# Performance work log

Measured on AMD Instinct MI355X. Metric: run time of the kernel, lower is better.

The kernel has to match this reference:

```python
import math
import jax
import jax.numpy as jnp
from jax import lax

D_MODEL = 1024
BATCH = 8
SEQ = 2048
DEPTH = 2

N_BRANCH = 4
MIX_W = D_MODEL // 2
RMS_EPS = 1e-6
HG_DK = 128
HG_HEADS = MIX_W // HG_DK
HG_DV = MIX_W // HG_HEADS
HG_CHUNK = 64
HG_TINY = 1e-30
RW_HEAD = 64
RW_HEADS = MIX_W // RW_HEAD
RW_DECAY_LORA = 64
RW_A_LORA = 64
RW_V_LORA = 32
RW_G_LORA = 128
RW_LN_EPS = 64e-5
S5_GROUP = 16
S5_GROUPS = MIX_W // S5_GROUP
S5_STATE = 64
MB_HEADDIM = 64
MB_HEADS = MIX_W // MB_HEADDIM
MB_GROUPS = 2
MB_STATE = 128
MB_CONV = 4
MB_CHUNK = 128
FF_HIDDEN = -(-8 * D_MODEL // (3 * 256)) * 256
GATE_COLS = N_BRANCH * D_MODEL
HG_COLS = 4 * MIX_W
RW_COLS = 3 * MIX_W + RW_DECAY_LORA + RW_A_LORA + RW_G_LORA
S5_COLS = MIX_W
MB_XBC = MIX_W + 2 * MB_GROUPS * MB_STATE
MB_COLS = MIX_W + MB_XBC + MB_HEADS
IN_COLS = GATE_COLS + HG_COLS + RW_COLS + S5_COLS + MB_COLS


def rmsnorm(x, w):
    xf = x.astype(jnp.float32)
    y = xf * lax.rsqrt(jnp.mean(xf * xf, axis=-1, keepdims=True) + RMS_EPS)
    return (y * w.astype(jnp.float32)).astype(x.dtype)


def causal_shift(z):
    return jnp.pad(z, ((0, 0), (1, 0), (0, 0)))[:, :-1]


def segsum_exp(a):
    T = a.shape[-1]
    rep = jnp.broadcast_to(a[..., :, None], a.shape + (T,))
    strict = jnp.tril(jnp.ones((T, T), dtype=bool), -1)
    cs = jnp.cumsum(jnp.where(strict, rep, 0.0), axis=-2)
    return jnp.where(jnp.tril(jnp.ones((T, T), dtype=bool)), jnp.exp(cs), 0.0)


def hgrn2_mixer(z, lower_bound, norm_w):
    bsz, seq, _ = z.shape
    nc = seq // HG_CHUNK
    q, f, i, g = jnp.split(z.astype(jnp.float32), 4, axis=-1)
    lb = lower_bound.astype(jnp.float32)
    q = jax.nn.silu(q)
    log_f = jnp.log(jnp.maximum(lb + (1.0 - lb) * jax.nn.sigmoid(f), HG_TINY))
    k = (1.0 - lb) * jax.nn.sigmoid(-f)

    def to_chunks(t):
        return t.reshape(bsz, nc, HG_CHUNK, HG_HEADS, -1).transpose(1, 0, 3, 2, 4)

    causal = jnp.tril(jnp.ones((HG_CHUNK, HG_CHUNK), dtype=bool))[None, None, :, :, None]

    def chunk_step(state, inp):
        qc, kc, vc, lfc = inp
        b = jnp.cumsum(lfc, axis=2)
        diff = b[:, :, :, None, :] - b[:, :, None, :, :]
        decay = jnp.where(causal, jnp.exp(jnp.where(causal, diff, 0.0)), 0.0)
        att = jnp.sum(qc[:, :, :, None, :] * kc[:, :, None, :, :] * decay, axis=-1)
        o = jnp.einsum('bhts,bhsv->bhtv', att, vc) + jnp.einsum('bhtk,bhkv->bhtv', qc * jnp.exp(b), state)
        b_last = b[:, :, -1:, :]
        state = (jnp.exp(b_last[:, :, 0, :])[..., None] * state
                 + jnp.einsum('bhsk,bhsv->bhkv', kc * jnp.exp(b_last - b), vc))
        return state, o

    state0 = jnp.zeros((bsz, HG_HEADS, HG_DK, HG_DV), jnp.float32)
    _, o = lax.scan(chunk_step, state0, (to_chunks(q), to_chunks(k), to_chunks(i), to_chunks(log_f)))
    o = o.transpose(1, 0, 3, 2, 4).reshape(bsz, seq, HG_HEADS, HG_DV)
    o = rmsnorm(o, norm_w.reshape(HG_HEADS, HG_DV)).reshape(bsz, seq, MIX_W)
    return (o * jax.nn.silu(g)).astype(z.dtype)


def rwkv7_recurrence(r, w, k, v, a, b):
    bsz, _, h, n = r.shape

    def step(state, inp):
        r_t, w_t, k_t, v_t, a_t, b_t = inp
        sa = jnp.einsum('bhvk,bhk->bhv', state, a_t)
        state = (state * w_t[:, :, None, :] + sa[..., None] * b_t[:, :, None, :]
                 + v_t[..., None] * k_t[:, :, None, :])
        return state, jnp.einsum('bhvk,bhk->bhv', state, r_t)

    xs = (jnp.moveaxis(r, 1, 0), jnp.moveaxis(w, 1, 0), jnp.moveaxis(k, 1, 0),
          jnp.moveaxis(v, 1, 0), jnp.moveaxis(a, 1, 0), jnp.moveaxis(b, 1, 0))
    _, y = lax.scan(step, jnp.zeros((bsz, h, n, n), jnp.float32), xs)
    return jnp.moveaxis(y, 0, 1)


def rwkv7_mixer(z, v_first, vres, mu, w0, w2, a0, a2, g2, k_k, k_a, r_k, ln_w, ln_b):
    bsz, seq, _ = z.shape
    zf = z.astype(jnp.float32)
    zs = zf + (causal_shift(zf) - zf) * mu
    r, k, v, xw, xa, xg = jnp.split(
        zs, [MIX_W, 2 * MIX_W, 3 * MIX_W, 3 * MIX_W + RW_DECAY_LORA,
             3 * MIX_W + RW_DECAY_LORA + RW_A_LORA], axis=-1)
    w_log = -jax.nn.softplus(-(w0 + jnp.tanh(xw) @ w2)) - 0.5
    decay = jnp.exp(-jnp.exp(w_log))
    if vres is None:
        v_first = v
    else:
        v0, v1, v2 = vres
        v = v + (v_first - v) * jax.nn.sigmoid(v0 + (v @ v1) @ v2)
    a = jax.nn.sigmoid(a0 + xa @ a2)
    g = jax.nn.sigmoid(xg) @ g2

    def heads(t):
        return t.reshape(bsz, seq, RW_HEADS, RW_HEAD)

    kk = heads(k * k_k)
    kk = kk / jnp.maximum(jnp.sqrt(jnp.sum(kk * kk, axis=-1, keepdims=True)), 1e-12)
    k = heads(k * (1.0 + (a - 1.0) * k_a))
    r, vh, ah = heads(r), heads(v), heads(a)
    y = rwkv7_recurrence(r, heads(decay), k, vh, -kk, kk * ah)
    mean = jnp.mean(y, axis=-1, keepdims=True)
    var = jnp.mean(jnp.square(y - mean), axis=-1, keepdims=True)
    y = ((y - mean) * lax.rsqrt(var + RW_LN_EPS) * ln_w.reshape(RW_HEADS, RW_HEAD)
         + ln_b.reshape(RW_HEADS, RW_HEAD))
    y = y + jnp.sum(r * k * r_k, axis=-1, keepdims=True) * vh
    y = y.reshape(bsz, seq, MIX_W) * g
    return y.astype(z.dtype), v_first


def complex_affine_combine(e1, e2):
    a1r, a1i, b1r, b1i = e1
    a2r, a2i, b2r, b2i = e2
    return (a2r * a1r - a2i * a1i, a2r * a1i + a2i * a1r,
            a2r * b1r - a2i * b1i + b2r, a2r * b1i + a2i * b1r + b2i)


def s5_mixer(z, a_re, a_im, b_re, b_im, c_re, c_im, d_skip, log_dt, w_glu, b_glu):
    bsz, seq, _ = z.shape
    u = z.astype(jnp.float32)
    ug = u.reshape(bsz, seq, S5_GROUPS, S5_GROUP)
    dt = jnp.exp(log_dt)[:, None]
    mag = jnp.exp(dt * a_re)
    lam_re, lam_im = mag * jnp.cos(dt * a_im), mag * jnp.sin(dt * a_im)
    den = a_re * a_re + a_im * a_im
    coef_re = ((lam_re - 1.0) * a_re + lam_im * a_im) / den
    coef_im = (lam_im * a_re - (lam_re - 1.0) * a_im) / den
    bb_re = coef_re[..., None] * b_re - coef_im[..., None] * b_im
    bb_im = coef_re[..., None] * b_im + coef_im[..., None] * b_re
    bu_re = jnp.einsum('bsgc,gnc->bsgn', ug, bb_re)
    bu_im = jnp.einsum('bsgc,gnc->bsgn', ug, bb_im)
    elems = (jnp.broadcast_to(lam_re, bu_re.shape), jnp.broadcast_to(lam_im, bu_re.shape), bu_re, bu_im)
    _, _, h_re, h_im = lax.associative_scan(complex_affine_combine, elems, axis=1)
    y = jnp.einsum('bsgn,gcn->bsgc', h_re, c_re) - jnp.einsum('bsgn,gcn->bsgc', h_im, c_im)
    y = y.reshape(bsz, seq, MIX_W) + d_skip * u
    y = jax.nn.gelu(y)
    y = y * jax.nn.sigmoid(y @ w_glu + b_glu)
    return y.astype(z.dtype)


def ssd_chunked(x, a, b, c):
    bsz, seq, h, p = x.shape
    nc = seq // MB_CHUNK
    x = x.reshape(bsz, nc, MB_CHUNK, h, p)
    b = b.reshape(bsz, nc, MB_CHUNK, h, -1)
    c = c.reshape(bsz, nc, MB_CHUNK, h, -1)
    a = a.reshape(bsz, nc, MB_CHUNK, h).transpose(0, 3, 1, 2)
    a_cum = jnp.cumsum(a, axis=-1)
    scores = jnp.einsum('bclhn,bcshn->bhcls', c, b) * segsum_exp(a)
    y_diag = jnp.einsum('bhcls,bcshp->bclhp', scores, x)
    decay_states = jnp.exp(a_cum[..., -1:] - a_cum)
    states = jnp.einsum('bclhn,bhcl,bclhp->bchpn', b, decay_states, x)
    states = jnp.concatenate([jnp.zeros_like(states[:, :1]), states], axis=1)
    decay_chunk = segsum_exp(jnp.pad(a_cum[..., -1], ((0, 0), (0, 0), (1, 0))))
    states = jnp.einsum('bhzc,bchpn->bzhpn', decay_chunk, states)[:, :-1]
    y_off = jnp.einsum('bclhn,bchpn,bhcl->bclhp', c, states, jnp.exp(a_cum))
    return (y_diag + y_off).reshape(bsz, seq, h, p)


def mamba2_mixer(z, conv_w, conv_b, dt_bias, a_log, d_skip, norm_w):
    bsz, seq, _ = z.shape
    zf = z.astype(jnp.float32)
    gate, xbc, dt_raw = jnp.split(zf, [MIX_W, MIX_W + MB_XBC], axis=-1)
    xp = jnp.pad(xbc, ((0, 0), (MB_CONV - 1, 0), (0, 0)))
    conv = conv_b
    for j in range(MB_CONV):
        conv = conv + xp[:, j:j + seq] * conv_w[j]
    xbc = jax.nn.silu(conv)
    xs, bm, cm = jnp.split(xbc, [MIX_W, MIX_W + MB_GROUPS * MB_STATE], axis=-1)
    rep = MB_HEADS // MB_GROUPS
    bm = jnp.repeat(bm.reshape(bsz, seq, MB_GROUPS, MB_STATE), rep, axis=2)
    cm = jnp.repeat(cm.reshape(bsz, seq, MB_GROUPS, MB_STATE), rep, axis=2)
    xs = xs.reshape(bsz, seq, MB_HEADS, MB_HEADDIM)
    dt = jax.nn.softplus(dt_raw + dt_bias)
    a = -jnp.exp(a_log.astype(jnp.float32))
    y = ssd_chunked(xs * dt[..., None], a * dt, bm, cm) + d_skip[:, None] * xs
    y = rmsnorm(y.reshape(bsz, seq, MIX_W) * jax.nn.silu(gate), norm_w)
    return y.astype(z.dtype)


def swiglu(h, w_in, w_out):
    gate, up = jnp.split(h @ w_in, 2, axis=-1)
    return (jax.nn.silu(gate) * up) @ w_out


def setup_inputs(seed: int = 0) -> dict:
    key = jax.random.key(seed)
    keys = jax.random.split(key, 48)
    counter = [0]

    def nk():
        counter[0] += 1
        return keys[counter[0] - 1]

    def nrm(shape, scale):
        return scale * jax.random.normal(nk(), shape, jnp.float32)

    def unif(shape, lo, hi):
        return jax.random.uniform(nk(), shape, jnp.float32, lo, hi)

    L = DEPTH
    Lv = DEPTH - 1
# ... rest of the reference not shown
```

## Files before the change

kernel.hip:

```cpp
#include <hip/hip_runtime.h>
#include <hip/hip_cooperative_groups.h>
#include <cstdio>
#include <cstdint>
namespace cg = cooperative_groups;

#ifndef COOP
#define COOP 1
#endif

#define LAS __attribute__((address_space(3)))
typedef unsigned short bf16_t;
typedef __attribute__((ext_vector_type(8))) short bf16x8;
typedef __attribute__((ext_vector_type(4))) float f32x4;
typedef __attribute__((ext_vector_type(4))) unsigned u32x4;

constexpr int T_TOK = 16384, SEQ = 2048, DM = 1024;
constexpr int IN_COLS = 9992, NZ = 5896, ZS = 5904;
constexpr int ZHG = 0, ZRW = 2048, ZS5 = 3840, ZMB = 4352;
constexpr int FFH = 2816;
constexpr int NPH_LAYER = 10, NPHASES = 21;

constexpr size_t OFF_WTIN   = 0;
constexpr size_t OFF_WTGATE = OFF_WTIN + (size_t)5896 * 1024 * 2;
constexpr size_t OFF_WTBR   = OFF_WTGATE + (size_t)4096 * 1024 * 2;
constexpr size_t OFF_WTOUT  = OFF_WTBR + (size_t)4 * 1024 * 512 * 2;
constexpr size_t OFF_WTF1   = OFF_WTOUT + (size_t)1024 * 1024 * 2;
constexpr size_t OFF_WTF2   = OFF_WTF1 + (size_t)5632 * 1024 * 2;
constexpr size_t OFF_WTGLU  = OFF_WTF2 + (size_t)1024 * 2816 * 2;
constexpr size_t OFF_U      = OFF_WTGLU + (size_t)512 * 512 * 2;
constexpr size_t OFF_Z      = OFF_U + (size_t)T_TOK * 1024 * 2;
constexpr size_t OFF_VF     = OFF_Z + (size_t)T_TOK * ZS * 2;
constexpr size_t OFF_BAR    = OFF_VF + (size_t)T_TOK * 512 * 2;
constexpr size_t OFF_WTGATE_B = OFF_BAR + 16384;
constexpr size_t OFF_WB_B     = OFF_WTGATE_B + (size_t)4096 * 1024 * 2;
constexpr size_t OFF_LORA     = OFF_WB_B + (OFF_U - OFF_WTBR);
constexpr size_t LORA_STRIDE  = 524288;
constexpr size_t LO_G2 = 0, LO_W2 = 131072, LO_A2 = 196608, LO_V1 = 262144, LO_V2 = 294912;
constexpr size_t WS_NEED      = OFF_LORA + 2 * LORA_STRIDE;
constexpr size_t DELTA_GATE   = OFF_WTGATE_B - OFF_WTGATE;
constexpr size_t DELTA_WB     = OFF_WB_B - OFF_WTBR;
#define WOFF_GATE(l) (OFF_WTGATE + (size_t)(l) * DELTA_GATE)
#define WOFF(off, l) ((off) + (size_t)(l) * DELTA_WB)

struct Params {
  const float* in[41];
  float* out;
  char* ws;
};

enum { I_X = 0, I_NORM_MIX, I_W_IN, I_W_BRANCH, I_W_OUT, I_NORM_FFN, I_W_FFN_IN, I_W_FFN_OUT, I_NORM_FINAL,
       I_HG_LB, I_HG_NW, I_RW_MU, I_RW_W0, I_RW_W2, I_RW_A0, I_RW_A2, I_RW_G2, I_RW_KK, I_RW_KA, I_RW_RK,
       I_RW_LNW, I_RW_LNB, I_RW_V0, I_RW_V1, I_RW_V2, I_S5_ARE, I_S5_AIM, I_S5_BRE, I_S5_BIM, I_S5_CRE,
       I_S5_CIM, I_S5_D, I_S5_LOGDT, I_S5_WGLU, I_S5_BGLU, I_MB_CONVW, I_MB_CONVB, I_MB_DTB, I_MB_ALOG,
       I_MB_D, I_MB_NW };

__device__ __forceinline__ float bf2f(bf16_t v) { return __uint_as_float(((unsigned)v) << 16); }
typedef __attribute__((ext_vector_type(2))) __bf16 bf16x2_t;
__device__ __forceinline__ unsigned pack2(float a, float b) {
  bf16x2_t v;
  v[0] = (__bf16)a;
  v[1] = (__bf16)b;
  return __builtin_bit_cast(unsigned, v);
}
__device__ __forceinline__ bf16_t f2bf(float f) { return (bf16_t)(pack2(f, 0.f) & 0xffffu); }
__device__ __forceinline__ void store_pair_bf16(bf16_t* p_sub0, const int lane, uint2 a, uint2 b, const bool ok = true) {
  auto rx = __builtin_amdgcn_permlane16_swap(a.x, b.x, false, false);
  auto ry = __builtin_amdgcn_permlane16_swap(a.y, b.y, false, false);
  const int off = ((lane >> 4) & 1) * 16 + (lane >> 5) * 8;
  if (ok) *reinterpret_cast<uint4*>(p_sub0 + off) = uint4{(unsigned)rx[0], (unsigned)ry[0], (unsigned)rx[1], (unsigned)ry[1]};
}
__device__ __forceinline__ float sigmoidf_(float x) { return 1.f / (1.f + __expf(-x)); }
__device__ __forceinline__ float siluf_(float x) { return x / (1.f + __expf(-x)); }
__device__ __forceinline__ float softplusf_(float x) { return x > 20.f ? x : log1pf(__expf(x)); }
__device__ __forceinline__ float gelu_tanh(float x) {
  float u = 0.7978845608028654f * (x + 0.044715f * x * x * x);
  return 0.5f * x * (1.f + tanhf(u));
}
__device__ __forceinline__ float frcp(float x) { return __builtin_amdgcn_rcpf(x); }
__device__ __forceinline__ float fsigmoid(float x) { return frcp(1.f + __expf(-x)); }
__device__ __forceinline__ float fsilu(float x) { return x * frcp(1.f + __expf(-x)); }
__device__ __forceinline__ float fsoftplus(float x) { return x > 20.f ? x : __logf(1.f + __expf(x)); }
__device__ __forceinline__ float ftanh(float x) {
  float e = __expf(2.f * fminf(fmaxf(x, -15.f), 15.f));
  return (e - 1.f) * frcp(e + 1.f);
}
__device__ __forceinline__ float fgelu(float x) {
  float u = 0.7978845608028654f * (x + 0.044715f * x * x * x);
  return 0.5f * x * (1.f + ftanh(u));
}

__device__ __forceinline__ float quad_sum(float x) {
  x += __builtin_bit_cast(float, __builtin_amdgcn_update_dpp(0, __builtin_bit_cast(int, x), 0xB1, 0xF, 0xF, true));
  x += __builtin_bit_cast(float, __builtin_amdgcn_update_dpp(0, __builtin_bit_cast(int, x), 0x4E, 0xF, 0xF, true));
  return x;
}
__device__ __forceinline__ float oct_sum(float x) {
  x = quad_sum(x);
  x += __builtin_bit_cast(float, __builtin_amdgcn_update_dpp(0, __builtin_bit_cast(int, x), 0x141, 0xF, 0xF, true));
  return x;
}
__device__ __forceinline__ float sum16(float x) {
  x += __shfl_xor(x, 1); x += __shfl_xor(x, 2); x += __shfl_xor(x, 4); x += __shfl_xor(x, 8);
  return x;
}
__device__ __forceinline__ float sum64(float x) {
  x = sum16(x); x += __shfl_xor(x, 16); x += __shfl_xor(x, 32);
  return x;
}

__device__ __forceinline__ int opaque_tid() {
  int t = threadIdx.x;
  asm volatile("" : "+v"(t));
  return t;
}

template <int BN>
__device__ __forceinline__ void gemm_mainloop(f32x4 (&acc)[4][BN / 32], const bf16_t* A, int lda, int m0,
                                              const bf16_t* Bt, int ldb, int n0, int nmax, int K, char* smem, const int tid) {
  const int lane = tid & 63, wid = tid >> 6, wm = wid >> 1, wn = wid & 1;
  const int q = tid & 7, r0 = tid >> 3;
  unsigned offA[4], offB[BN / 32];
#pragma unroll
  for (int i = 0; i < 4; ++i) offA[i] = ((unsigned)(m0 + r0 + 32 * i) * (unsigned)lda + (unsigned)q * 8u) * 2u;
#pragma unroll
  for (int i = 0; i < BN / 32; ++i) {
    int row = n0 + r0 + 32 * i;
    row = row < nmax ? row : nmax;
    offB[i] = ((unsigned)row * (unsigned)ldb + (unsigned)q * 8u) * 2u;
  }
  const unsigned sto = (unsigned)r0 * 128u + (unsigned)((q ^ ((r0 >> 1) & 7)) << 4);
  unsigned aoff[4], boff[BN / 32];
#pragma unroll
  for (int mi = 0; mi < 4; ++mi) {
    int row = wm * 64 + mi * 16 + (lane & 15);
    aoff[mi] = (unsigned)row * 128u + (unsigned)(((lane >> 4) ^ ((row >> 1) & 7)) << 4);
  }
#pragma unroll
  for (int ni = 0; ni < BN / 32; ++ni) {
    int row = wn * (BN / 2) + ni * 16 + (lane & 15);
    boff[ni] = (unsigned)row * 128u + (unsigned)(((lane >> 4) ^ ((row >> 1) & 7)) << 4);
  }
  const char* Ab = reinterpret_cast<const char*>(A);
  const char* Bb = reinterpret_cast<const char*>(Bt);
  const int nk = K >> 6;
  constexpr bool WIDE = (BN == 128);
  u32x4 Ra0, Ra1, Ra2, Ra3, Rb0, Rb1, Rb2, Rb3;
  u32x4 Qa0, Qa1, Qa2, Qa3, Qb0, Qb1, Qb2, Qb3;
#define GLOAD(P, TILE)                                                         \
  {                                                                            \
    const char* Ak_ = Ab + (size_t)(TILE) * 128;                               \
    const char* Bk_ = Bb + (size_t)(TILE) * 128;                               \
    P##a0 = *reinterpret_cast<const u32x4*>(Ak_ + offA[0]);                    \
    P##a1 = *reinterpret_cast<const u32x4*>(Ak_ + offA[1]);                    \
    P##a2 = *reinterpret_cast<const u32x4*>(Ak_ + offA[2]);                    \
    P##a3 = *reinterpret_cast<const u32x4*>(Ak_ + offA[3]);                    \
    P##b0 = *reinterpret_cast<const u32x4*>(Bk_ + offB[0]);                    \
    P##b1 = *reinterpret_cast<const u32x4*>(Bk_ + offB[1]);                    \
    if (WIDE) {                                                                \
      P##b2 = *reinterpret_cast<const u32x4*>(Bk_ + offB[BN / 32 - 2]);        \
      P##b3 = *reinterpret_cast<const u32x4*>(Bk_ + offB[BN / 32 - 1]);        \
    }                                                                          \
  }
#define SSTORE(P, BUF)                                                         \
  {                                                                            \
    char* ad_ = smem + (BUF) * 16384 + sto;                                    \
    char* bd_ = smem + 32768 + (BUF) * (BN * 128) + sto;                       \
    *reinterpret_cast<u32x4*>(ad_) = P##a0;                                    \
    *reinterpret_cast<u32x4*>(ad_ + 4096) = P##a1;                             \
    *reinterpret_cast<u32x4*>(ad_ + 8192) = P##a2;                             \
    *reinterpret_cast<u32x4*>(ad_ + 12288) = P##a3;                            \
    *reinterpret_cast<u32x4*>(bd_) = P##b0;                                    \
    *reinterpret_cast<u32x4*>(bd_ + 4096) = P##b1;                             \
    if (WIDE) {                                                                \
      *reinterpret_cast<u32x4*>(bd_ + 8192) = P##b2;                           \
      *reinterpret_cast<u32x4*>(bd_ + 12288) = P##b3;                          \
    }                                                                          \
  }
#define COMPUTE(BUF)                                                           \
  {                                                                            \
    const char* a_s = smem + (BUF) * 16384;                                    \
    const char* b_s = smem + 32768 + (BUF) * (BN * 128);                       \
    _Pragma("unroll") for (int ks = 0; ks < 2; ++ks) {                         \
      bf16x8 af[4], bfr[BN / 32];                                              \
      _Pragma("unroll") for (int mi = 0; mi < 4; ++mi)                         \
          af[mi] = *reinterpret_cast<const bf16x8*>(a_s + (aoff[mi] ^ (ks * 64)));       \
      _Pragma("unroll") for (int ni = 0; ni < BN / 32; ++ni)                   \
          bfr[ni] = *reinterpret_cast<const bf16x8*>(b_s + (boff[ni] ^ (ks * 64)));      \
      _Pragma("unroll") for (int mi = 0; mi < 4; ++mi)                         \
        _Pragma("unroll") for (int ni = 0; ni < BN / 32; ++ni)                 \
          acc[mi][ni] = __builtin_amdgcn_mfma_f32_16x16x32_bf16(bfr[ni], af[mi], acc[mi][ni], 0, 0, 0); \
    }                                                                          \
  }
  if constexpr (WIDE && false) {
    GLOAD(R, 0);
    SSTORE(R, 0);
    GLOAD(R, 1);
    if (nk > 2) GLOAD(Q, 2);
    __syncthreads();
#pragma unroll 1
    for (int kt = 0; kt < nk; kt += 2) {
      __builtin_amdgcn_sched_barrier(0);
      COMPUTE(0);
      __builtin_amdgcn_sched_barrier(0);
      SSTORE(R, 1);
      if (kt + 3 < nk) GLOAD(R, kt + 3);
      __syncthreads();
      __builtin_amdgcn_sched_barrier(0);
      COMPUTE(1);
      __builtin_amdgcn_sched_barrier(0);
      if (kt + 2 < nk) SSTORE(Q, 0);
      if (kt + 4 < nk) GLOAD(Q, kt + 4);
      __syncthreads();
    }
  } else {
    GLOAD(R, 0);
    SSTORE(R, 0);
    __syncthreads();
#pragma unroll 1
    for (int kt = 0; kt < nk; ++kt) {
      const int buf = kt & 1;
      const bool more = (kt + 1 < nk);
      if (more) GLOAD(R, kt + 1);
      __builtin_amdgcn_sched_barrier(0);
      COMPUTE(buf);
      __builtin_amdgcn_sched_barrier(0);
      if (more) SSTORE(R, buf ^ 1);
      __syncthreads();
    }
  }
#undef GLOAD
#undef SSTORE
#undef COMPUTE
}

template <int BN>
__device__ __forceinline__ void zero_acc(f32x4 (&acc)[4][BN / 32]) {
#pragma unroll
  for (int mi = 0; mi < 4; ++mi)
#pragma unroll
    for (int ni = 0; ni < BN / 32; ++ni) acc[mi][ni] = f32x4{0.f, 0.f, 0.f, 0.f};
}

#define RAW_BARRIER() do { asm volatile("s_waitcnt lgkmcnt(0)" ::: "memory"); __builtin_amdgcn_s_barrier(); } while (0)
template <int MROWS>
__device__ __forceinline__ void gemm_mainloop_glds(f32x4 (&acc)[MROWS / 32][4], const bf16_t* A, int lda, int m0, const bf16_t* Bt,
                                                   int ldb, int n0, int nmax, int K, char* smem, const int tid) {
  constexpr int NA = MROWS / 64;
  constexpr int NMI = MROWS / 32;
  constexpr int STAGE = (MROWS + 128) * 64;
  constexpr int BOFF = MROWS * 64;
  const int lane = tid & 63, wid = tid >> 6, wm = wid >> 1, wn = wid & 1;
  unsigned gA[NA], gB[2];
#pragma unroll
  for (int i = 0; i < NA; ++i) {
    const int row = (wid * NA + i) * 16 + (lane >> 2);
// ... 365 lines not shown
          const bf16x8 a = *reinterpret_cast<const bf16x8*>(sZv + (lane & 15) * 1040 + k0 * 2);
          const bf16x8 b = *reinterpret_cast<const bf16x8*>(v1t + (size_t)(ntile * 16 + (lane & 15)) * 512 + k0);
          tacc = __builtin_amdgcn_mfma_f32_16x16x32_bf16(a, b, tacc, 0, 0, 0);
        }
#pragma unroll
        for (int jj = 0; jj < 4; ++jj)
          sTmpF[(kh * 16 + (lane >> 4) * 4 + jj) * 32 + ntile * 16 + (lane & 15)] = tacc[jj];
      }
      __syncthreads();
      for (int e = tid; e < 512; e += 256) {
        int tok = e >> 5, r = e & 31;
        *reinterpret_cast<bf16_t*>(sTmp + tok * 80 + r * 2) = f2bf(sTmpF[tok * 32 + r] + sTmpF[(16 + tok) * 32 + r]);
      }
      __syncthreads();
      lora_mfma<32>(sTmp, 80, (const bf16_t*)(lo + LO_V2), acc, tid);
      const float* v0 = p.in[I_RW_V0] + (size_t)(l - 1) * 512;
#pragma unroll
      for (int i = 0; i < 8; ++i) {
        const int ch = (w * 8 + i) * 16 + (lane & 15);
        const float b0 = v0[ch];
#pragma unroll
        for (int jj = 0; jj < 4; ++jj) {
          const int tok = (lane >> 4) * 4 + jj;
          const float zv = bf2f(*reinterpret_cast<const bf16_t*>(sZv + tok * 1040 + ch * 2));
          const size_t idx = (size_t)(row0 + tok) * 512 + ch;
          const float vf = bf2f(VF[idx]);
          VF[idx] = f2bf(zv + (vf - zv) * fsigmoid(b0 + acc[i][jj]));
        }
      }
    }
    __syncthreads();
  }
}

__device__ void hg_scan(const Params& p, int l, int task, char* smem) {
  const int b = task >> 3, h = (task >> 1) & 3, vg = task & 1;
  float* sFg = reinterpret_cast<float*>(smem);
  float* sQs = sFg + 16 * 128;
  float* sO = sQs + 16 * 128;
  float* sVv = sO + 4 * 16 * 64;
  const int tid = opaque_tid(), w = tid >> 6, lane = tid & 63;
  bf16_t* Z = (bf16_t*)(p.ws + OFF_Z) + (size_t)b * SEQ * ZS;
  const int ks = tid & 127;
  float lb = 0.f;
  if (l > 0) {
    float x0 = p.in[I_HG_LB][h * 128 + ks], x1 = p.in[I_HG_LB][512 + h * 128 + ks];
    float m = fmaxf(x0, x1), e0 = expf(x0 - m), e1 = expf(x1 - m);
    lb = e1 / (e0 + e1);
  }
  float s[32];
#pragma unroll
  for (int j = 0; j < 32; ++j) s[j] = 0.f;
  const int vcol = ZHG + 1024 + h * 128 + vg * 64;
  const int qcol = ZHG + h * 128 + ks;
  bf16_t rq0, rq1, rq2, rq3, rq4, rq5, rq6, rq7, rf0, rf1, rf2, rf3, rf4, rf5, rf6, rf7, rv0, rv1, rv2, rv3;
#define HG_LOAD(T0)                                                                                \
  {                                                                                                \
    const bf16_t* zb = Z + (size_t)((T0) + (tid >> 7)) * ZS + qcol;                                \
    rq0 = zb[0]; rf0 = zb[512]; zb += 2 * ZS; rq1 = zb[0]; rf1 = zb[512]; zb += 2 * ZS;            \
    rq2 = zb[0]; rf2 = zb[512]; zb += 2 * ZS; rq3 = zb[0]; rf3 = zb[512]; zb += 2 * ZS;            \
    rq4 = zb[0]; rf4 = zb[512]; zb += 2 * ZS; rq5 = zb[0]; rf5 = zb[512]; zb += 2 * ZS;            \
    rq6 = zb[0]; rf6 = zb[512]; zb += 2 * ZS; rq7 = zb[0]; rf7 = zb[512];                          \
    const bf16_t* zv = Z + (size_t)((T0) + w) * ZS + vcol + lane;                                  \
    rv0 = zv[0]; rv1 = zv[4 * ZS]; rv2 = zv[8 * ZS]; rv3 = zv[12 * ZS];                            \
  }
#define HG_PUT1(I, RQ, RF)                                                                         \
  {                                                                                                \
    int t = (tid >> 7) + 2 * (I);                                                                  \
    sFg[t * 128 + ks] = fmaxf(lb + (1.f - lb) * fsigmoid(bf2f(RF)), 1e-30f);                       \
    sQs[t * 128 + ks] = fsilu(bf2f(RQ));                                                           \
  }
#define HG_PROCESS()                                                                               \
  {                                                                                                \
    HG_PUT1(0, rq0, rf0) HG_PUT1(1, rq1, rf1) HG_PUT1(2, rq2, rf2) HG_PUT1(3, rq3, rf3)            \
    HG_PUT1(4, rq4, rf4) HG_PUT1(5, rq5, rf5) HG_PUT1(6, rq6, rf6) HG_PUT1(7, rq7, rf7)            \
    sVv[(w)*64 + lane] = bf2f(rv0); sVv[(w + 4) * 64 + lane] = bf2f(rv1);                          \
    sVv[(w + 8) * 64 + lane] = bf2f(rv2); sVv[(w + 12) * 64 + lane] = bf2f(rv3);                   \
  }
  HG_LOAD(0);
  HG_PROCESS();
  __syncthreads();
  constexpr int NCH = SEQ / 16;
#pragma unroll 1
  for (int c = 0; c < NCH; ++c) {
    const int t0 = c * 16;
    const int tn = (c + 1 < NCH) ? t0 + 16 : t0;
    HG_LOAD(tn);
    __builtin_amdgcn_sched_barrier(0);
#pragma unroll 2
    for (int t = 0; t < 16; ++t) {
      const float v = sVv[t * 64 + lane];
      const float opv = (lane < 32) ? sFg[t * 128 + w * 32 + lane] : sQs[t * 128 + w * 32 + (lane - 32)];
      const int opi = __builtin_bit_cast(int, opv);
      float o = 0.f;
#pragma unroll
      for (int j = 0; j < 32; ++j) {
        const float fg = __builtin_bit_cast(float, __builtin_amdgcn_readlane(opi, j));
        const float qq = __builtin_bit_cast(float, __builtin_amdgcn_readlane(opi, 32 + j));
        const float kv = fmaf(-fg, v, v);
        s[j] = fmaf(s[j], fg, kv);
        o = fmaf(qq, s[j], o);
      }
      sO[(w * 16 + t) * 64 + lane] = o;
    }
    __builtin_amdgcn_sched_barrier(0);
    __syncthreads();
    {
      int t = tid >> 4, v4 = (tid & 15) * 4;
      float4 a = *reinterpret_cast<const float4*>(sO + (0 * 16 + t) * 64 + v4);
      float4 bq = *reinterpret_cast<const float4*>(sO + (1 * 16 + t) * 64 + v4);
      float4 cq = *reinterpret_cast<const float4*>(sO + (2 * 16 + t) * 64 + v4);
      float4 d = *reinterpret_cast<const float4*>(sO + (3 * 16 + t) * 64 + v4);
      uint2 o;
      o.x = pack2(a.x + bq.x + cq.x + d.x, a.y + bq.y + cq.y + d.y);
      o.y = pack2(a.z + bq.z + cq.z + d.z, a.w + bq.w + cq.w + d.w);
      *reinterpret_cast<uint2*>(Z + (size_t)(t0 + t) * ZS + vcol + v4) = o;
    }
    HG_PROCESS();
    __syncthreads();
  }
#undef HG_LOAD
#undef HG_PUT1
#undef HG_PROCESS
}

__device__ void mb_scan(const Params& p, int l, int task, char* smem) {
  const int b = task >> 3, hd = task & 7, g = hd >> 2;
  float* sB = reinterpret_cast<float*>(smem);
  float* sC = sB + 16 * 128;
  float* sX = sC + 16 * 128;
  float* sDt = sX + 16 * 64;
  float* sDA = sDt + 16;
  float* sO = sDA + 16;
  const int tid = opaque_tid(), w = tid >> 6, lane = tid & 63;
  bf16_t* Z = (bf16_t*)(p.ws + OFF_Z) + (size_t)b * SEQ * ZS;
  const float* cw = p.in[I_MB_CONVW] + (size_t)l * 4 * 1024;
  const float* cb = p.in[I_MB_CONVB] + (size_t)l * 1024;
  int ci0, ci1;
  {
    int ch = tid;
    ci0 = (ch < 64) ? hd * 64 + ch : (ch < 192 ? 512 + g * 128 + (ch - 64) : 768 + g * 128 + (ch - 192));
    ci1 = 768 + g * 128 + 64 + (tid & 63);
  }
  float* dstA = (tid < 64) ? (sX + tid) : (tid < 192 ? (sB + (tid - 64)) : (sC + (tid - 192)));
  const int strideA = (tid < 64) ? 64 : 128;
  const float w0a = cw[ci0], w1a = cw[1024 + ci0], w2a = cw[2048 + ci0], w3a = cw[3072 + ci0], ba = cb[ci0];
  const float w0b = cw[ci1], w1b = cw[1024 + ci1], w2b = cw[2048 + ci1], w3b = cw[3072 + ci1], bb = cb[ci1];
  const float Aneg = -expf(p.in[I_MB_ALOG][l * 8 + hd]);
  const float dtb = p.in[I_MB_DTB][l * 8 + hd];
  const float Dsk = p.in[I_MB_D][l * 8 + hd];
  float s[32];
#pragma unroll
  for (int j = 0; j < 32; ++j) s[j] = 0.f;
  float pa1 = 0.f, pa2 = 0.f, pa3 = 0.f, pb1 = 0.f, pb2 = 0.f, pb3 = 0.f;
  const int xcol = ZMB + 512;
  const int rt = tid >> 4, rp4 = (tid & 15) * 4;
  bf16_t xa0, xa1, xa2, xa3, xa4, xa5, xa6, xa7, xa8, xa9, xa10, xa11, xa12, xa13, xa14, xa15;
  bf16_t xb0, xb1, xb2, xb3, xb4, xb5, xb6, xb7, xb8, xb9, xb10, xb11, xb12, xb13, xb14, xb15;
  bf16_t rdt;
  uint2 gcur, gnext;
#define MB_LOAD(T0)                                                                                 \
  {                                                                                                 \
    const bf16_t* za = Z + (size_t)(T0) * ZS + xcol + ci0;                                          \
    xa0 = za[0]; xa1 = za[ZS]; xa2 = za[2 * ZS]; xa3 = za[3 * ZS]; xa4 = za[4 * ZS]; xa5 = za[5 * ZS];        \
    xa6 = za[6 * ZS]; xa7 = za[7 * ZS]; xa8 = za[8 * ZS]; xa9 = za[9 * ZS]; xa10 = za[10 * ZS];     \
    xa11 = za[11 * ZS]; xa12 = za[12 * ZS]; xa13 = za[13 * ZS]; xa14 = za[14 * ZS]; xa15 = za[15 * ZS];       \
    if (tid < 64) {                                                                                 \
      const bf16_t* zb = Z + (size_t)(T0) * ZS + xcol + ci1;                                        \
      xb0 = zb[0]; xb1 = zb[ZS]; xb2 = zb[2 * ZS]; xb3 = zb[3 * ZS]; xb4 = zb[4 * ZS]; xb5 = zb[5 * ZS];      \
      xb6 = zb[6 * ZS]; xb7 = zb[7 * ZS]; xb8 = zb[8 * ZS]; xb9 = zb[9 * ZS]; xb10 = zb[10 * ZS];   \
      xb11 = zb[11 * ZS]; xb12 = zb[12 * ZS]; xb13 = zb[13 * ZS]; xb14 = zb[14 * ZS]; xb15 = zb[15 * ZS];     \
    }                                                                                               \
    rdt = Z[(size_t)((T0) + (tid & 15)) * ZS + ZMB + 1536 + hd];                                    \
    gnext = *reinterpret_cast<const uint2*>(Z + (size_t)((T0) + rt) * ZS + ZMB + hd * 64 + rp4);    \
  }
#define MB_CONV_A(T, XR)                                                                            \
  {                                                                                                 \
    float xv = bf2f(XR);                                                                            \
    dstA[(T)*strideA] = fsilu(ba + w0a * pa3 + w1a * pa2 + w2a * pa1 + w3a * xv);                   \
    pa3 = pa2; pa2 = pa1; pa1 = xv;                                                                 \
  }
#define MB_CONV_B(T, XR)                                                                            \
  {                                                                                                 \
    float xv = bf2f(XR);                                                                            \
    sC[(T)*128 + 64 + tid] = fsilu(bb + w0b * pb3 + w1b * pb2 + w2b * pb1 + w3b * xv);              \
    pb3 = pb2; pb2 = pb1; pb1 = xv;                                                                 \
  }
#define MB_PROCESS()                                                                                \
  {                                                                                                 \
    MB_CONV_A(0, xa0) MB_CONV_A(1, xa1) MB_CONV_A(2, xa2) MB_CONV_A(3, xa3) MB_CONV_A(4, xa4)       \
    MB_CONV_A(5, xa5) MB_CONV_A(6, xa6) MB_CONV_A(7, xa7) MB_CONV_A(8, xa8) MB_CONV_A(9, xa9)       \
    MB_CONV_A(10, xa10) MB_CONV_A(11, xa11) MB_CONV_A(12, xa12) MB_CONV_A(13, xa13)                 \
    MB_CONV_A(14, xa14) MB_CONV_A(15, xa15)                                                         \
    if (tid < 64) {                                                                                 \
      MB_CONV_B(0, xb0) MB_CONV_B(1, xb1) MB_CONV_B(2, xb2) MB_CONV_B(3, xb3) MB_CONV_B(4, xb4)     \
      MB_CONV_B(5, xb5) MB_CONV_B(6, xb6) MB_CONV_B(7, xb7) MB_CONV_B(8, xb8) MB_CONV_B(9, xb9)     \
      MB_CONV_B(10, xb10) MB_CONV_B(11, xb11) MB_CONV_B(12, xb12) MB_CONV_B(13, xb13)               \
      MB_CONV_B(14, xb14) MB_CONV_B(15, xb15)                                                       \
    }                                                                                               \
    if (tid < 16) {                                                                                 \
      float dt = fsoftplus(bf2f(rdt) + dtb);                                                        \
      sDt[tid] = dt;                                                                                \
      sDA[tid] = __expf(Aneg * dt);                                                                 \
    }                                                                                               \
    gcur = gnext;                                                                                   \
  }
  MB_LOAD(0);
  MB_PROCESS();
  __syncthreads();
  constexpr int NCH = SEQ / 16;
#pragma unroll 1
  for (int c = 0; c < NCH; ++c) {
    const int t0 = c * 16;
    const bool more = (c + 1 < NCH);
    const int tn = more ? t0 + 16 : t0;
    MB_LOAD(tn);
    __builtin_amdgcn_sched_barrier(0);
#pragma unroll 2
    for (int t = 0; t < 16; ++t) {
      const float dA = sDA[t];
      const float xdt = sX[t * 64 + lane] * sDt[t];
      const float opv = (lane < 32) ? sB[t * 128 + w * 32 + lane] : sC[t * 128 + w * 32 + (lane - 32)];
      const int opi = __builtin_bit_cast(int, opv);
      float y = 0.f;
#pragma unroll
      for (int j = 0; j < 32; ++j) {
        const float bn = __builtin_bit_cast(float, __builtin_amdgcn_readlane(opi, j));
        const float cn = __builtin_bit_cast(float, __builtin_amdgcn_readlane(opi, 32 + j));
        s[j] = fmaf(s[j], dA, bn * xdt);
        y = fmaf(cn, s[j], y);
      }
      sO[(w * 16 + t) * 64 + lane] = y;
    }
    __builtin_amdgcn_sched_barrier(0);
    __syncthreads();
    {
      float4 a = *reinterpret_cast<const float4*>(sO + (0 * 16 + rt) * 64 + rp4);
      float4 bq = *reinterpret_cast<const float4*>(sO + (1 * 16 + rt) * 64 + rp4);
      float4 cq = *reinterpret_cast<const float4*>(sO + (2 * 16 + rt) * 64 + rp4);
      float4 d = *reinterpret_cast<const float4*>(sO + (3 * 16 + rt) * 64 + rp4);
      float4 xs = *reinterpret_cast<const float4*>(sX + rt * 64 + rp4);
      bf16_t* gp = Z + (size_t)(t0 + rt) * ZS + ZMB + hd * 64 + rp4;
      float g0 = bf2f((bf16_t)(gcur.x & 0xffff)), g1 = bf2f((bf16_t)(gcur.x >> 16));
      float g2 = bf2f((bf16_t)(gcur.y & 0xffff)), g3 = bf2f((bf16_t)(gcur.y >> 16));
      float y0 = a.x + bq.x + cq.x + d.x + Dsk * xs.x;
      float y1 = a.y + bq.y + cq.y + d.y + Dsk * xs.y;
      float y2 = a.z + bq.z + cq.z + d.z + Dsk * xs.z;
      float y3 = a.w + bq.w + cq.w + d.w + Dsk * xs.w;
      uint2 o;
      o.x = pack2(y0 * fsilu(g0), y1 * fsilu(g1));
      o.y = pack2(y2 * fsilu(g2), y3 * fsilu(g3));
      *reinterpret_cast<uint2*>(gp) = o;
    }
    __syncthreads();
    if (more) MB_PROCESS();
    __syncthreads();
  }
#undef MB_LOAD
#undef MB_CONV_A
#undef MB_CONV_B
#undef MB_PROCESS
}

__device__ void s5_scan(const Params& p, int l, int task, char* smem) {
  const int tid = opaque_tid(), w = tid >> 6, lane = tid & 63;
  const int b = task >> 3, g = (task & 7) * 4 + w;
  char* base = smem + w * 6144;
  float* sU = reinterpret_cast<float*>(base);
  char* sHb = base + 1024;
  bf16_t* Z = (bf16_t*)(p.ws + OFF_Z) + (size_t)b * SEQ * ZS + ZS5 + g * 16;
  const int n = lane;
  float lr, li, bbr[16], bbi[16];
  bf16x8 Bf0, Bf1, Bf2, Bf3;
  {
    float dt = expf(p.in[I_S5_LOGDT][l * 32 + g]);
    float are = p.in[I_S5_ARE][(l * 32 + g) * 64 + n], aim = p.in[I_S5_AIM][(l * 32 + g) * 64 + n];
    float mag = expf(dt * are);
    lr = mag * cosf(dt * aim); li = mag * sinf(dt * aim);
    float den = are * are + aim * aim;
    float cr = ((lr - 1.f) * are + li * aim) / den;
    float ci = (li * are - (lr - 1.f) * aim) / den;
    const float* bre = p.in[I_S5_BRE] + ((size_t)(l * 32 + g) * 64 + n) * 16;
    const float* bim = p.in[I_S5_BIM] + ((size_t)(l * 32 + g) * 64 + n) * 16;
#pragma unroll
    for (int c = 0; c < 16; ++c) {
      float br = bre[c], bi = bim[c];
      bbr[c] = cr * br - ci * bi;
      bbi[c] = cr * bi + ci * br;
    }
    const float* cre = p.in[I_S5_CRE] + (size_t)(l * 32 + g) * 16 * 64 + (lane & 15) * 64;
    const float* cim = p.in[I_S5_CIM] + (size_t)(l * 32 + g) * 16 * 64 + (lane & 15) * 64;
#pragma unroll
    for (int j = 0; j < 8; ++j) {
      const int kb = 8 * (lane >> 4) + j;
      const int n0 = kb >> 1;
      const bool im = (j & 1);
      Bf0[j] = (short)f2bf(im ? -cim[n0] : cre[n0]);
      Bf1[j] = (short)f2bf(im ? -cim[n0 + 16] : cre[n0 + 16]);
      Bf2[j] = (short)f2bf(im ? -cim[n0 + 32] : cre[n0 + 32]);
      Bf3[j] = (short)f2bf(im ? -cim[n0 + 48] : cre[n0 + 48]);
    }
  }
  const float dsk = p.in[I_S5_D][l * 512 + g * 16 + (lane & 15)];
  const int pt = lane >> 2, pc4 = (lane & 3) * 4;
  float hr = 0.f, hi = 0.f;
  uint2 unext = *reinterpret_cast<const uint2*>(Z + (size_t)pt * ZS + pc4);
  constexpr int NCH = SEQ / 16;
#pragma unroll 1
  for (int c = 0; c < NCH; ++c) {
    const int t0 = c * 16;
    {
      const uint2 ur = unext;
      *reinterpret_cast<float4*>(sU + pt * 16 + pc4) =
          float4{bf2f((bf16_t)(ur.x & 0xffff)), bf2f((bf16_t)(ur.x >> 16)), bf2f((bf16_t)(ur.y & 0xffff)), bf2f((bf16_t)(ur.y >> 16))};
      const int tn = (c + 1 < NCH) ? t0 + 16 : t0;
      unext = *reinterpret_cast<const uint2*>(Z + (size_t)(tn + pt) * ZS + pc4);
    }
    __builtin_amdgcn_sched_barrier(0);
    __syncthreads();
#pragma unroll 2
    for (int t = 0; t < 16; ++t) {
      const float4* u4 = reinterpret_cast<const float4*>(sU + t * 16);
      float bur = 0.f, bui = 0.f;
#pragma unroll
      for (int q = 0; q < 4; ++q) {
        float4 u = u4[q];
        bur = fmaf(bbr[q * 4 + 0], u.x, bur); bui = fmaf(bbi[q * 4 + 0], u.x, bui);
        bur = fmaf(bbr[q * 4 + 1], u.y, bur); bui = fmaf(bbi[q * 4 + 1], u.y, bui);
        bur = fmaf(bbr[q * 4 + 2], u.z, bur); bui = fmaf(bbi[q * 4 + 2], u.z, bui);
        bur = fmaf(bbr[q * 4 + 3], u.w, bur); bui = fmaf(bbi[q * 4 + 3], u.w, bui);
      }
      float nr = lr * hr - li * hi + bur;
      float ni = lr * hi + li * hr + bui;
      hr = nr; hi = ni;
      *reinterpret_cast<unsigned*>(sHb + t * 272 + n * 4) = pack2(hr, hi);
    }
    __syncthreads();
    {
      f32x4 acc = f32x4{0.f, 0.f, 0.f, 0.f};
      const char* ap = sHb + (lane & 15) * 272 + (lane >> 4) * 16;
      acc = __builtin_amdgcn_mfma_f32_16x16x32_bf16(*reinterpret_cast<const bf16x8*>(ap), Bf0, acc, 0, 0, 0);
      acc = __builtin_amdgcn_mfma_f32_16x16x32_bf16(*reinterpret_cast<const bf16x8*>(ap + 64), Bf1, acc, 0, 0, 0);
      acc = __builtin_amdgcn_mfma_f32_16x16x32_bf16(*reinterpret_cast<const bf16x8*>(ap + 128), Bf2, acc, 0, 0, 0);
      acc = __builtin_amdgcn_mfma_f32_16x16x32_bf16(*reinterpret_cast<const bf16x8*>(ap + 192), Bf3, acc, 0, 0, 0);
      const int cc = lane & 15, tb = (lane >> 4) * 4;
#pragma unroll
      for (int jj = 0; jj < 4; ++jj) {
        float y = acc[jj] + dsk * sU[(tb + jj) * 16 + cc];
        Z[(size_t)(t0 + tb + jj) * ZS + cc] = f2bf(fgelu(y));
      }
    }
    __syncthreads();
  }
}

__device__ void rw_scan(const Params& p, int l, int task, char* smem) {
  const int b = task >> 3, h = task & 7;
  float* sR = reinterpret_cast<float*>(smem);
  float* sW = sR + 1024;
  float* sK = sW + 1024;
  float* sA = sK + 1024;
  float* sBb = sA + 1024;
  float* sV = sBb + 1024;
  float* sY = sV + 1024;
  float* sBonus = sY + 1024;
  const int tid = opaque_tid(), w = tid >> 6, lane = tid & 63;
  const size_t tokbase = (size_t)b * SEQ;
  bf16_t* Z = (bf16_t*)(p.ws + OFF_Z) + tokbase * ZS;
  const bf16_t* LW = (const bf16_t*)(p.ws + OFF_U) + tokbase * 512;
  const bf16_t* LA = LW + (size_t)T_TOK * 512;
  const bf16_t* VF = (const bf16_t*)(p.ws + OFF_VF) + tokbase * 512;
  const int st = tid >> 4, c4 = (tid & 15) * 4, ch = h * 64 + c4;
  float mur[4], muk[4], w0[4], a0[4], kk_[4], ka_[4], rk_[4], lnw[4], lnb[4];
#pragma unroll
  for (int e = 0; e < 4; ++e) {
    mur[e] = p.in[I_RW_MU][l * 1792 + ch + e];
    muk[e] = p.in[I_RW_MU][l * 1792 + 512 + ch + e];
    w0[e] = p.in[I_RW_W0][l * 512 + ch + e];
    a0[e] = p.in[I_RW_A0][l * 512 + ch + e];
    kk_[e] = p.in[I_RW_KK][l * 512 + ch + e];
    ka_[e] = p.in[I_RW_KA][l * 512 + ch + e];
    rk_[e] = p.in[I_RW_RK][l * 512 + ch + e];
    lnw[e] = p.in[I_RW_LNW][l * 512 + ch + e];
    lnb[e] = p.in[I_RW_LNB][l * 512 + ch + e];
  }
  const int rg = lane >> 3, kq = lane & 7, vrow = w * 16 + rg * 2;
  float S0[8], S1[8];
#pragma unroll
  for (int j = 0; j < 8; ++j) { S0[j] = 0.f; S1[j] = 0.f; }
  uint2 rc, kc, rp, kp, lwv, lav, vfv;
#define RW_LOAD(T0)                                                                                 \
  {                                                                                                 \
    const int s_ = (T0) + st;                                                                       \
    const bf16_t* zr = Z + (size_t)s_ * ZS + ZRW + ch;                                              \
    rc = *reinterpret_cast<const uint2*>(zr);                                                       \
    kc = *reinterpret_cast<const uint2*>(zr + 512);                                                 \
    rp = uint2{0u, 0u}; kp = uint2{0u, 0u};                                                         \
    if (s_ > 0) { rp = *reinterpret_cast<const uint2*>(zr - ZS); kp = *reinterpret_cast<const uint2*>(zr - ZS + 512); } \
    lwv = *reinterpret_cast<const uint2*>(LW + (size_t)s_ * 512 + ch);                              \
    lav = *reinterpret_cast<const uint2*>(LA + (size_t)s_ * 512 + ch);                              \
    vfv = *reinterpret_cast<const uint2*>(VF + (size_t)s_ * 512 + ch);                              \
  }
#define RW_PROCESS()                                                                                \
  {                                                                                                 \
    float r4[4], k4[4], kkv[4], av[4], wv[4], vv[4];                                                \
    float n2 = 0.f;                                                                                 \
    _Pragma("unroll") for (int e = 0; e < 4; ++e) {                                                 \
// ... 571 lines not shown
```

Measured before the change: 4.464 ms.

## Spread Mamba2 conv tail across all waves, fold D skip into scan, drop barrier

```diff
diff --git a/kernel.hip b/kernel.hip
--- a/kernel.hip
+++ b/kernel.hip
@@ -100,7 +100,8 @@
   return x;
 }
 __device__ __forceinline__ float sum16(float x) {
-  x += __shfl_xor(x, 1); x += __shfl_xor(x, 2); x += __shfl_xor(x, 4); x += __shfl_xor(x, 8);
+  x = oct_sum(x);
+  x += __builtin_bit_cast(float, __builtin_amdgcn_update_dpp(0, __builtin_bit_cast(int, x), 0x140, 0xF, 0xF, true));
   return x;
 }
 __device__ __forceinline__ float sum64(float x) {
@@ -772,11 +773,12 @@
   float s[32];
 #pragma unroll
   for (int j = 0; j < 32; ++j) s[j] = 0.f;
-  float pa1 = 0.f, pa2 = 0.f, pa3 = 0.f, pb1 = 0.f, pb2 = 0.f, pb3 = 0.f;
+  float pa1 = 0.f, pa2 = 0.f, pa3 = 0.f;
+  const int tq = (tid >> 6) * 4;
   const int xcol = ZMB + 512;
   const int rt = tid >> 4, rp4 = (tid & 15) * 4;
   bf16_t xa0, xa1, xa2, xa3, xa4, xa5, xa6, xa7, xa8, xa9, xa10, xa11, xa12, xa13, xa14, xa15;
-  bf16_t xb0, xb1, xb2, xb3, xb4, xb5, xb6, xb7, xb8, xb9, xb10, xb11, xb12, xb13, xb14, xb15;
+  bf16_t xb0, xb1, xb2, xb3, xb4, xb5, xb6;
   bf16_t rdt;
   uint2 gcur, gnext;
 #define MB_LOAD(T0)                                                                                 \
@@ -785,11 +787,12 @@
     xa0 = za[0]; xa1 = za[ZS]; xa2 = za[2 * ZS]; xa3 = za[3 * ZS]; xa4 = za[4 * ZS]; xa5 = za[5 * ZS];        \
     xa6 = za[6 * ZS]; xa7 = za[7 * ZS]; xa8 = za[8 * ZS]; xa9 = za[9 * ZS]; xa10 = za[10 * ZS];     \
     xa11 = za[11 * ZS]; xa12 = za[12 * ZS]; xa13 = za[13 * ZS]; xa14 = za[14 * ZS]; xa15 = za[15 * ZS];       \
-    if (tid < 64) {                                                                                 \
-      const bf16_t* zb = Z + (size_t)(T0) * ZS + xcol + ci1;                                        \
-      xb0 = zb[0]; xb1 = zb[ZS]; xb2 = zb[2 * ZS]; xb3 = zb[3 * ZS]; xb4 = zb[4 * ZS]; xb5 = zb[5 * ZS];      \
-      xb6 = zb[6 * ZS]; xb7 = zb[7 * ZS]; xb8 = zb[8 * ZS]; xb9 = zb[9 * ZS]; xb10 = zb[10 * ZS];   \
-      xb11 = zb[11 * ZS]; xb12 = zb[12 * ZS]; xb13 = zb[13 * ZS]; xb14 = zb[14 * ZS]; xb15 = zb[15 * ZS];     \
+    {                                                                                               \
+      const int r0_ = (T0) + tq - 3;                                                                \
+      const bf16_t* zb = Z + (ptrdiff_t)r0_ * ZS + xcol + ci1;                                      \
+      xb0 = (r0_ >= 0) ? zb[0] : (bf16_t)0; xb1 = (r0_ + 1 >= 0) ? zb[ZS] : (bf16_t)0;              \
+      xb2 = (r0_ + 2 >= 0) ? zb[2 * ZS] : (bf16_t)0;                                                \
+      xb3 = zb[3 * ZS]; xb4 = zb[4 * ZS]; xb5 = zb[5 * ZS]; xb6 = zb[6 * ZS];                       \
     }                                                                                               \
     rdt = Z[(size_t)((T0) + (tid & 15)) * ZS + ZMB + 1536 + hd];                                    \
     gnext = *reinterpret_cast<const uint2*>(Z + (size_t)((T0) + rt) * ZS + ZMB + hd * 64 + rp4);    \
@@ -800,24 +803,16 @@
     dstA[(T)*strideA] = fsilu(ba + w0a * pa3 + w1a * pa2 + w2a * pa1 + w3a * xv);                   \
     pa3 = pa2; pa2 = pa1; pa1 = xv;                                                                 \
   }
-#define MB_CONV_B(T, XR)                                                                            \
-  {                                                                                                 \
-    float xv = bf2f(XR);                                                                            \
-    sC[(T)*128 + 64 + tid] = fsilu(bb + w0b * pb3 + w1b * pb2 + w2b * pb1 + w3b * xv);              \
-    pb3 = pb2; pb2 = pb1; pb1 = xv;                                                                 \
-  }
+#define MB_CONV_B(J, X0, X1, X2, X3)                                                                \
+  sC[(tq + (J)) * 128 + 64 + (tid & 63)] = fsilu(bb + w0b * bf2f(X0) + w1b * bf2f(X1) + w2b * bf2f(X2) + w3b * bf2f(X3));
 #define MB_PROCESS()                                                                                \
   {                                                                                                 \
     MB_CONV_A(0, xa0) MB_CONV_A(1, xa1) MB_CONV_A(2, xa2) MB_CONV_A(3, xa3) MB_CONV_A(4, xa4)       \
     MB_CONV_A(5, xa5) MB_CONV_A(6, xa6) MB_CONV_A(7, xa7) MB_CONV_A(8, xa8) MB_CONV_A(9, xa9)       \
     MB_CONV_A(10, xa10) MB_CONV_A(11, xa11) MB_CONV_A(12, xa12) MB_CONV_A(13, xa13)                 \
     MB_CONV_A(14, xa14) MB_CONV_A(15, xa15)                                                         \
-    if (tid < 64) {                                                                                 \
-      MB_CONV_B(0, xb0) MB_CONV_B(1, xb1) MB_CONV_B(2, xb2) MB_CONV_B(3, xb3) MB_CONV_B(4, xb4)     \
-      MB_CONV_B(5, xb5) MB_CONV_B(6, xb6) MB_CONV_B(7, xb7) MB_CONV_B(8, xb8) MB_CONV_B(9, xb9)     \
-      MB_CONV_B(10, xb10) MB_CONV_B(11, xb11) MB_CONV_B(12, xb12) MB_CONV_B(13, xb13)               \
-      MB_CONV_B(14, xb14) MB_CONV_B(15, xb15)                                                       \
-    }                                                                                               \
+    MB_CONV_B(0, xb0, xb1, xb2, xb3) MB_CONV_B(1, xb1, xb2, xb3, xb4)                               \
+    MB_CONV_B(2, xb2, xb3, xb4, xb5) MB_CONV_B(3, xb3, xb4, xb5, xb6)                               \
     if (tid < 16) {                                                                                 \
       float dt = fsoftplus(bf2f(rdt) + dtb);                                                        \
       sDt[tid] = dt;                                                                                \
@@ -839,10 +834,11 @@
 #pragma unroll 2
     for (int t = 0; t < 16; ++t) {
       const float dA = sDA[t];
-      const float xdt = sX[t * 64 + lane] * sDt[t];
+      const float xs_ = sX[t * 64 + lane];
+      const float xdt = xs_ * sDt[t];
       const float opv = (lane < 32) ? sB[t * 128 + w * 32 + lane] : sC[t * 128 + w * 32 + (lane - 32)];
       const int opi = __builtin_bit_cast(int, opv);
-      float y = 0.f;
+      float y = (w == 0) ? Dsk * xs_ : 0.f;
 #pragma unroll
       for (int j = 0; j < 32; ++j) {
         const float bn = __builtin_bit_cast(float, __builtin_amdgcn_readlane(opi, j));
@@ -859,20 +855,18 @@
       float4 bq = *reinterpret_cast<const float4*>(sO + (1 * 16 + rt) * 64 + rp4);
       float4 cq = *reinterpret_cast<const float4*>(sO + (2 * 16 + rt) * 64 + rp4);
       float4 d = *reinterpret_cast<const float4*>(sO + (3 * 16 + rt) * 64 + rp4);
-      float4 xs = *reinterpret_cast<const float4*>(sX + rt * 64 + rp4);
       bf16_t* gp = Z + (size_t)(t0 + rt) * ZS + ZMB + hd * 64 + rp4;
       float g0 = bf2f((bf16_t)(gcur.x & 0xffff)), g1 = bf2f((bf16_t)(gcur.x >> 16));
       float g2 = bf2f((bf16_t)(gcur.y & 0xffff)), g3 = bf2f((bf16_t)(gcur.y >> 16));
-      float y0 = a.x + bq.x + cq.x + d.x + Dsk * xs.x;
-      float y1 = a.y + bq.y + cq.y + d.y + Dsk * xs.y;
-      float y2 = a.z + bq.z + cq.z + d.z + Dsk * xs.z;
-      float y3 = a.w + bq.w + cq.w + d.w + Dsk * xs.w;
+      float y0 = a.x + bq.x + cq.x + d.x;
+      float y1 = a.y + bq.y + cq.y + d.y;
+      float y2 = a.z + bq.z + cq.z + d.z;
+      float y3 = a.w + bq.w + cq.w + d.w;
       uint2 o;
       o.x = pack2(y0 * fsilu(g0), y1 * fsilu(g1));
       o.y = pack2(y2 * fsilu(g2), y3 * fsilu(g3));
       *reinterpret_cast<uint2*>(gp) = o;
     }
-    __syncthreads();
     if (more) MB_PROCESS();
     __syncthreads();
   }
```

Measured after the change: 4.433 ms. No clear change (-0.7%).
